# Performance work log

Hardware: AMD Instinct MI355X
Metric: run time of the kernel (lower is better)

The kernel has to match this reference:

```python
"""Hybrid streaming encoder trunk: one inference step for two request groups sharing weights.

Each layer (DEPTH layers, identical structure, separate weights):
  adaLN(c) -> shift/scale/gate for two sub-layers
  mixing sub-layer: RMSNorm, modulate, ONE combined input projection D_MODEL -> D_IN whose columns are
    partitioned into  [pool channels (512) | sgu u (512) | sgu v (512)],
    mixer A: multi-scale causal average pooling (4 channel groups, trailing windows 2/4/8/16,
             cumulative-sum form) minus the token, per-group linear map, per-channel scale
    mixer B: gMLP spatial gating unit on 128-position chunks, 4 head groups, each with its own
             lower-triangular (diagonal included) 128x128 position-mixing matrix and bias
    outputs concatenated [A | B] -> ONE output projection -> gated residual add
  channel sub-layer: RMSNorm, modulate, squared-ReLU MLP (4*D_MODEL) -> gated residual add
Final RMSNorm.

Inputs:
  x_prompt   (BATCH, SEQ, D_MODEL)          first frames of new streams, positions 0..SEQ-1
  x_sample   (DEC_BATCH, DEC_SEQ, D_MODEL)  next frames, positions PAST_LEN..PAST_LEN+DEC_SEQ-1
  state_pool (DEPTH, DEC_BATCH, POOL_KEEP, POOL_WIDTH)  last 15 pooling-input rows per layer
  c_prompt   (BATCH, D_MODEL), c_sample (DEC_BATCH, D_MODEL)  conditioning vectors
  weights (leading DEPTH axis where per layer)
Output tuple:
  y_prompt             (BATCH, SEQ, D_MODEL)
  y_sample             (DEC_BATCH, DEC_SEQ, D_MODEL)
  state_pool_prompt    (DEPTH, BATCH, POOL_KEEP, POOL_WIDTH)      pooling rows left by the prompt
  state_pool_sample    (DEPTH, DEC_BATCH, POOL_KEEP, POOL_WIDTH)  updated pooling rows of the sample group
  state_sgu_v_sample   (DEPTH, DEC_BATCH, DEC_SEQ, SGU_WIDTH)     normalised v rows of the open 128-chunk
"""
import jax, jax.numpy as jnp
from jax import lax

D_MODEL = 1024
BATCH = 16
SEQ = 4096
DEPTH = 2
DEC_BATCH = 8
DEC_SEQ = 64
PAST_LEN = 4096

D_MIX = D_MODEL
POOL_WIDTH = D_MIX // 2
POOL_GROUPS = 4
POOL_GROUP_DIM = POOL_WIDTH // POOL_GROUPS
POOL_WINDOWS = (2, 4, 8, 16)
POOL_KEEP = max(POOL_WINDOWS) - 1
SGU_WIDTH = D_MIX - POOL_WIDTH
SGU_HEADS = 4
SGU_HEAD_DIM = SGU_WIDTH // SGU_HEADS
SGU_CHUNK = 128
D_IN = POOL_WIDTH + 2 * SGU_WIDTH
D_FF = 4 * D_MODEL
N_MOD = 6
EPS = 1e-6


def rms_norm(x, g):
    xf = x.astype(jnp.float32)
    y = xf * lax.rsqrt(jnp.mean(xf * xf, axis=-1, keepdims=True) + EPS)
    return (y * g.astype(jnp.float32)).astype(x.dtype)


def layer_norm(x, g, b):
    xf = x.astype(jnp.float32)
    mu = jnp.mean(xf, axis=-1, keepdims=True)
    var = jnp.mean(jnp.square(xf - mu), axis=-1, keepdims=True)
    y = (xf - mu) * lax.rsqrt(var + EPS)
    return (y * g.astype(jnp.float32) + b.astype(jnp.float32)).astype(x.dtype)


def pool_mixer(a, prev, pos0, w_pool, scale):
    """a: (B, L, POOL_WIDTH), prev: (B, POOL_KEEP, POOL_WIDTH) earlier pooling-input rows.
    Trailing mean over window w (count = frames available) minus the token, per-group linear, scale."""
    B, L, _ = a.shape
    xp = jnp.concatenate([prev.astype(a.dtype), a], axis=1)
    xf = xp.astype(jnp.float32)
    csum = jnp.concatenate([jnp.zeros((B, 1, POOL_WIDTH), jnp.float32),
                            jnp.cumsum(xf, axis=1)], axis=1)
    pos = pos0 + jnp.arange(L, dtype=jnp.int32)
    means = []
    for g, w in enumerate(POOL_WINDOWS):
        sl = slice(g * POOL_GROUP_DIM, (g + 1) * POOL_GROUP_DIM)
        hi = csum[:, POOL_KEEP + 1:, sl]
        lo = csum[:, POOL_KEEP + 1 - w:POOL_KEEP + 1 - w + L, sl]
        cnt = jnp.minimum(pos + 1, w).astype(jnp.float32)
        means.append((hi - lo) / cnt[None, :, None])
    pooled = jnp.concatenate(means, axis=-1)
    d = (pooled - a.astype(jnp.float32)).astype(a.dtype)
    d = d.reshape(B, L, POOL_GROUPS, POOL_GROUP_DIM)
    out = jnp.einsum('blgc,gcd->blgd', d, w_pool).reshape(B, L, POOL_WIDTH) * scale
    new_prev = xp[:, -POOL_KEEP:]
    return out, new_prev


def spatial_gating(u, v, w_s, b_s):
    """u, v: (B, L, SGU_WIDTH); chunks of SGU_CHUNK positions (or one open chunk of L < SGU_CHUNK).
    out = u * (tril(W_s) v + b) per head group."""
    B, L, _ = v.shape
    T = min(L, SGU_CHUNK)
    n = L // T
    mask = jnp.tril(jnp.ones((T, T), dtype=bool))
    w = jnp.where(mask[None], w_s[:, :T, :T], jnp.zeros((), w_s.dtype))
    vh = v.reshape(B, n, T, SGU_HEADS, SGU_HEAD_DIM)
    mixed = jnp.einsum('hts,bnshc->bnthc', w, vh) + b_s[:, :T].T[None, None, :, :, None]
    return u * mixed.reshape(B, L, SGU_WIDTH)


def trunk_layer(x, c, prev_pool, pos0, w_ada, b_ada, norm_mix_g, w_in, w_pool, pool_scale,
                v_norm_g, v_norm_b, w_spatial, b_spatial, w_out, norm_ffn_g, w_ff1, w_ff2):
    mod = jax.nn.silu(c) @ w_ada + b_ada
    sh1, sc1, g1, sh2, sc2, g2 = jnp.split(mod, N_MOD, axis=-1)
    h = rms_norm(x, norm_mix_g) * (1.0 + sc1[:, None]) + sh1[:, None]
    z = h @ w_in
    a = z[..., :POOL_WIDTH]
    u = jax.nn.gelu(z[..., POOL_WIDTH:POOL_WIDTH + SGU_WIDTH], approximate=False)
    v = layer_norm(jax.nn.gelu(z[..., POOL_WIDTH + SGU_WIDTH:], approximate=False), v_norm_g, v_norm_b)
    ya, new_prev = pool_mixer(a, prev_pool, pos0, w_pool, pool_scale)
    yb = spatial_gating(u, v, w_spatial, b_spatial)
    x = x + g1[:, None] * (jnp.concatenate([ya, yb], axis=-1) @ w_out)
    h2 = rms_norm(x, norm_ffn_g) * (1.0 + sc2[:, None]) + sh2[:, None]
    f = jnp.square(jax.nn.relu(h2 @ w_ff1)) @ w_ff2
    x = x + g2[:, None] * f
    return x, new_prev, v


def setup_inputs(seed: int = 0) -> dict:
    key = jax.random.key(seed)
    ks = jax.random.split(key, 20)
    f32 = jnp.float32
    nrm = lambda k, shape: jax.random.normal(k, shape, f32)
    return {
        "x_prompt": nrm(ks[0], (BATCH, SEQ, D_MODEL)),
        "x_sample": nrm(ks[1], (DEC_BATCH, DEC_SEQ, D_MODEL)),
        "state_pool": nrm(ks[2], (DEPTH, DEC_BATCH, POOL_KEEP, POOL_WIDTH)),
        "c_prompt": nrm(ks[3], (BATCH, D_MODEL)),
        "c_sample": nrm(ks[4], (DEC_BATCH, D_MODEL)),
        "w_ada": nrm(ks[5], (DEPTH, D_MODEL, N_MOD * D_MODEL)) * (0.5 * D_MODEL ** -0.5),
        "b_ada": nrm(ks[6], (DEPTH, N_MOD * D_MODEL)) * 0.02,
        "norm_mix_g": 1.0 + 0.05 * nrm(ks[7], (DEPTH, D_MODEL)),
        "w_in": nrm(ks[8], (DEPTH, D_MODEL, D_IN)) * D_MODEL ** -0.5,
        "w_pool": nrm(ks[9], (DEPTH, POOL_GROUPS, POOL_GROUP_DIM, POOL_GROUP_DIM)) * POOL_GROUP_DIM ** -0.5,
        "pool_scale": 1.0 + 0.1 * nrm(ks[10], (DEPTH, POOL_WIDTH)),
        "v_norm_g": 1.0 + 0.05 * nrm(ks[11], (DEPTH, SGU_WIDTH)),
        "v_norm_b": 0.02 * nrm(ks[12], (DEPTH, SGU_WIDTH)),
        "w_spatial": nrm(ks[13], (DEPTH, SGU_HEADS, SGU_CHUNK, SGU_CHUNK)) * SGU_CHUNK ** -0.5,
        "b_spatial": 1.0 + 0.1 * nrm(ks[14], (DEPTH, SGU_HEADS, SGU_CHUNK)),
        "w_out": nrm(ks[15], (DEPTH, D_MIX, D_MODEL)) * D_MIX ** -0.5,
        "norm_ffn_g": 1.0 + 0.05 * nrm(ks[16], (DEPTH, D_MODEL)),
        "w_ff1": nrm(ks[17], (DEPTH, D_MODEL, D_FF)) * D_MODEL ** -0.5,
        "w_ff2": nrm(ks[18], (DEPTH, D_FF, D_MODEL)) * D_FF ** -0.5,
        "final_norm_g": 1.0 + 0.05 * nrm(ks[19], (D_MODEL,)),
    }


def reference(x_prompt, x_sample, state_pool, c_prompt, c_sample, w_ada, b_ada, norm_mix_g, w_in,
              w_pool, pool_scale, v_norm_g, v_norm_b, w_spatial, b_spatial, w_out, norm_ffn_g,
              w_ff1, w_ff2, final_norm_g):
    xp, xs = x_prompt, x_sample
    pool_p, pool_s, v_s = [], [], []
    for l in range(DEPTH):
        lw = (w_ada[l], b_ada[l], norm_mix_g[l], w_in[l], w_pool[l], pool_scale[l], v_norm_g[l],
              v_norm_b[l], w_spatial[l], b_spatial[l], w_out[l], norm_ffn_g[l], w_ff1[l], w_ff2[l])
        prev0 = jnp.zeros((xp.shape[0], POOL_KEEP, POOL_WIDTH), xp.dtype)
        xp, np_p, _ = trunk_layer(xp, c_prompt, prev0, 0, *lw)
        xs, np_s, vs = trunk_layer(xs, c_sample, state_pool[l], PAST_LEN, *lw)
        pool_p.append(np_p)
        pool_s.append(np_s)
        v_s.append(vs)
    y_prompt = rms_norm(xp, final_norm_g)
    y_sample = rms_norm(xs, final_norm_g)
    state_pool_prompt = jnp.stack(pool_p, axis=0)
    state_pool_sample = jnp.stack(pool_s, axis=0)
    state_sgu_v_sample = jnp.stack(v_s, axis=0)
    return (y_prompt, y_sample, state_pool_prompt, state_pool_sample, state_sgu_v_sample)
```

## Files before the change

### kernel.hip

```cpp
#include <hip/hip_runtime.h>
#include <hip/hip_cooperative_groups.h>
#include <cstdio>
namespace cg = cooperative_groups;

#ifndef MK_SINGLE
#define MK_SINGLE 1
#endif

#define LAS __attribute__((address_space(3)))
typedef unsigned short bf16_t;
typedef short bf16x8 __attribute__((ext_vector_type(8)));
typedef short s16x4 __attribute__((ext_vector_type(4)));
typedef float f32x4 __attribute__((ext_vector_type(4)));
typedef float f32x2 __attribute__((ext_vector_type(2)));
typedef unsigned u32x4 __attribute__((ext_vector_type(4)));
typedef unsigned u32x2 __attribute__((ext_vector_type(2)));

constexpr int D = 1024, NBP = 16, SEQ = 4096, MP = NBP * SEQ, NBS = 8, DSEQ = 64, MS = NBS * DSEQ, MT = MP + MS;
constexpr int DIN = 1536, DFF = 4096, DEPTH = 2, NBT = NBP + NBS, PW = 512, SW = 512, NMOD = 6 * D;
constexpr float EPS = 1e-6f;
constexpr int NTHREADS = 512;

constexpr size_t WS_WIN_T = 0;
constexpr size_t WS_WOUT_T = WS_WIN_T + (size_t)DEPTH * DIN * D * 2;
constexpr size_t WS_W1_T = WS_WOUT_T + (size_t)DEPTH * D * D * 2;
constexpr size_t WS_W2_T = WS_W1_T + (size_t)DEPTH * DFF * D * 2;
constexpr size_t WS_WP_T = WS_W2_T + (size_t)DEPTH * DFF * D * 2;
constexpr size_t WS_WSP = WS_WP_T + (size_t)DEPTH * 4 * 128 * 128 * 2;
constexpr size_t WS_MOD = WS_WSP + (size_t)DEPTH * 4 * 128 * 128 * 2;
constexpr size_t WS_SHWIN = WS_MOD + (size_t)DEPTH * NBT * NMOD * 4;
constexpr size_t WS_SHW1 = WS_SHWIN + (size_t)DEPTH * NBT * DIN * 4;
constexpr size_t WS_SSQ1 = WS_SHW1 + (size_t)DEPTH * NBT * DFF * 4;
constexpr size_t WS_SSQ2 = WS_SSQ1 + (size_t)MT * 16 * 4;
constexpr size_t WS_STV = WS_SSQ2 + (size_t)MT * 16 * 4;
constexpr size_t WS_XG = WS_STV + (size_t)MT * 16 * 4;
constexpr size_t WS_F1 = WS_XG + (size_t)MT * D * 2;
constexpr size_t WS_A = WS_F1;
constexpr size_t WS_U = WS_A + (size_t)MT * PW * 2;
constexpr size_t WS_GV = WS_U + (size_t)MT * SW * 2;
constexpr size_t WS_CAT = WS_GV + (size_t)MT * SW * 2;
constexpr size_t WS_BAR = WS_F1 + (size_t)MT * DFF * 2;
constexpr size_t WS_BAR_BYTES = 16384;
constexpr size_t WS_END = WS_BAR + WS_BAR_BYTES;

constexpr size_t OUT_Y = 0;
constexpr size_t OUT_SPP = (size_t)MT * D;
constexpr size_t OUT_SPS = OUT_SPP + (size_t)DEPTH * NBP * 15 * PW;
constexpr size_t OUT_SV = OUT_SPS + (size_t)DEPTH * NBS * 15 * PW;

struct Params {
    const float* in[20];
    float* out;
    unsigned char* ws;
    int ph_lo, ph_hi;
};
enum { I_XP = 0, I_XS, I_SPOOL, I_CP, I_CS, I_WADA, I_BADA, I_GMIX, I_WIN, I_WPOOL, I_PSCALE, I_VG, I_VB, I_WSP, I_BSP, I_WOUT, I_GFFN, I_W1, I_W2, I_GFIN };

__device__ __forceinline__ unsigned cvt_pk_bf16(float lo, float hi) { unsigned r; asm volatile("v_cvt_pk_bf16_f32 %0, %1, %2" : "=v"(r) : "v"(lo), "v"(hi)); return r; }
__device__ __forceinline__ float bflo(unsigned w) { return __uint_as_float(w << 16); }
__device__ __forceinline__ float bfhi(unsigned w) { return __uint_as_float(w & 0xffff0000u); }
__device__ __forceinline__ int batch_of(int row) { return row < MP ? (row >> 12) : NBP + ((row - MP) >> 6); }
__device__ __forceinline__ f32x2 gelu_pk(f32x2 v) {
    const f32x2 av = __builtin_elementwise_abs(v), d = av * 0.2316418882f + 1.0f;
    f32x2 t; t.x = __builtin_amdgcn_rcpf(d.x); t.y = __builtin_amdgcn_rcpf(d.y);
    f32x2 q = t * 0.5307027145f + (-0.7265760135f); q = q * t + 0.7107068705f; q = q * t + (-0.142248368f); q = q * t + 0.127414796f; q = q * t;
    const f32x2 s = (v * v) * (-0.72134752044f);
    f32x2 e; e.x = __builtin_amdgcn_exp2f(s.x); e.y = __builtin_amdgcn_exp2f(s.y);
    const f32x2 m = v * (q * e), r = v - m;
    f32x2 o; o.x = v.x < 0.f ? m.x : r.x; o.y = v.y < 0.f ? m.y : r.y; return o;
}
__device__ __forceinline__ f32x4 gelu4(f32x4 v) { f32x2 a = gelu_pk((f32x2){v[0], v[1]}), b = gelu_pk((f32x2){v[2], v[3]}); return (f32x4){a.x, a.y, b.x, b.y}; }
__device__ __forceinline__ float wave_sum(float v) {
#pragma unroll
    for (int o = 32; o >= 1; o >>= 1) v += __shfl_xor(v, o);
// ... 87 lines not shown
            PG8_WAIT_V(6); PG8_BAR; PG8_MMA(1, 1, At, B1); PG8_BAR;
        }
        E(acc, cur, wr, wc, fr, fq);
        if (!has_next) break;
#pragma unroll
        for (int a = 0; a < 2; ++a)
#pragma unroll
            for (int b = 0; b < 2; ++b)
#pragma unroll
                for (int m = 0; m < 4; ++m)
#pragma unroll
                    for (int n = 0; n < 2; ++n) acc[a][b][m][n] = (f32x4){0.f, 0.f, 0.f, 0.f};
        cur = nxt; cA = nA; cB = nB; ++ui;
    }
    PG8_WAIT_V(0);
    if (wr == 0) PG8_BAR;
    PG8_BAR;
#undef PG8_SA
#undef PG8_SB
#undef PG8_STAGE
#undef PG8_LDA
#undef PG8_LDB
#undef PG8_MMA
#undef PG8_WAIT_V
#undef PG8_WAIT_L
#undef PG8_BAR
#undef PG8_SCHED
}
}

typedef f32x4 AccT[2][2][4][2];

__device__ __forceinline__ f32x4 ldg4(const void* base, unsigned off) { return *(const f32x4*)((const char*)base + off); }
__device__ __forceinline__ void stg4(void* base, unsigned off, f32x4 v) { *(f32x4*)((char*)base + off) = v; }
__device__ __forceinline__ void stg2(void* base, unsigned off, u32x2 v) { *(u32x2*)((char*)base + off) = v; }
__device__ __forceinline__ void stf2(void* base, unsigned off, f32x2 v) { *(f32x2*)((char*)base + off) = v; }
__device__ __forceinline__ void stf1(void* base, unsigned off, float v) { *(float*)((char*)base + off) = v; }
__device__ __forceinline__ u32x2 pack4(f32x4 z) { u32x2 w; w.x = cvt_pk_bf16(z[0], z[1]); w.y = cvt_pk_bf16(z[2], z[3]); return w; }
constexpr unsigned CO[2][2] = {{0u, 16u}, {128u, 144u}};

struct EpiIn {
    const float* ssq1; const float* shw; bf16_t* A; bf16_t* U; bf16_t* GV; float* stv;
    __device__ __forceinline__ void operator()(const AccT& acc, const pg8::Unit& u, int wr, int wc, int fr, int fq) const {
        const int rowu = u.pm * 256 + wr * 64;
        const unsigned colb = (unsigned)(u.pn * 256 + wc * 32 + 4 * fq), rowb = (unsigned)(rowu + fr);
        bf16_t* const dbase = u.pn < 2 ? A : (u.pn < 4 ? U - 512 : GV - 1024);
        const float* bias = shw + (size_t)batch_of(rowu) * DIN;
        f32x4 pp[2][4], bv[2][2];
#pragma unroll
        for (int ai = 0; ai < 2; ++ai)
#pragma unroll
            for (int m = 0; m < 4; ++m) pp[ai][m] = ldg4(ssq1, ((rowb + ai * 128 + m * 16) * 16 + fq * 4) * 4);
#pragma unroll
        for (int bj = 0; bj < 2; ++bj)
#pragma unroll
            for (int n = 0; n < 2; ++n) bv[bj][n] = ldg4(bias, (colb + CO[bj][n]) * 4);
        float rstd[2][4];
#pragma unroll
        for (int ai = 0; ai < 2; ++ai)
#pragma unroll
            for (int m = 0; m < 4; ++m) { const f32x4 p = pp[ai][m]; rstd[ai][m] = rsqrtf(quad_row_sum((p[0] + p[1]) + (p[2] + p[3])) * (1.0f / D) + EPS); }
#pragma unroll
        for (int ai = 0; ai < 2; ++ai) {
            float s1[4], s2[4];
#pragma unroll
            for (int m = 0; m < 4; ++m) {
                const unsigned row = rowb + ai * 128 + m * 16;
                float t1 = 0.f, t2 = 0.f;
#pragma unroll
                for (int bj = 0; bj < 2; ++bj)
#pragma unroll
                    for (int n = 0; n < 2; ++n) {
                        f32x4 z = acc[ai][bj][m][n] * rstd[ai][m] + bv[bj][n];
                        if (u.pn >= 2) z = gelu4(z);
                        if (u.pn >= 4) { t1 += (z[0] + z[1]) + (z[2] + z[3]); t2 += (z[0] * z[0] + z[1] * z[1]) + (z[2] * z[2] + z[3] * z[3]); }
                        stg2(dbase, (row * 512 + colb + CO[bj][n]) * 2, pack4(z));
                    }
                s1[m] = t1; s2[m] = t2;
            }
            if (u.pn >= 4) {
#pragma unroll
                for (int m = 0; m < 4; ++m) {
                    const float a = quad_row_sum(s1[m]), b = quad_row_sum(s2[m]);
                    if (fq == 0) stf2(stv, ((rowb + ai * 128 + m * 16) * 16 + ((u.pn - 4) * 4 + wc) * 2) * 4, (f32x2){a, b});
                }
            }
        }
    }
};
struct EpiRes {
    const float* xp; const float* xs; const float* xres_in;
    float* xres; const float* gate;
    const float* gnext; const float* scnext;
    bf16_t* XG; float* ssq;
    __device__ __forceinline__ void operator()(const AccT& acc, const pg8::Unit& u, int wr, int wc, int fr, int fq) const {
        const int rowu = u.pm * 256 + wr * 64;
        const unsigned colb = (unsigned)(u.pn * 256 + wc * 32 + 4 * fq), rowb = (unsigned)(rowu + fr);
        const float* const xin = xres_in ? xres_in : (u.pm >= MP / 256 ? xs - (size_t)MP * D : xp);
        float ssr[8];
        f32x4 gt[2][2], gm[2][2];
        f32x4 ring[3][2][2];
        int bcur = -1;
#define ER_LOADROW(r_, slot_) do { const unsigned ro_ = (rowb + ((r_) >> 2) * 128 + ((r_) & 3) * 16) * D + colb; \
            _Pragma("unroll") for (int bj = 0; bj < 2; ++bj) _Pragma("unroll") for (int n = 0; n < 2; ++n) ring[slot_][bj][n] = ldg4(xin, (ro_ + CO[bj][n]) * 4); } while (0)
#pragma unroll
        for (int r = 0; r < 8; ++r) {
            const int ai = r >> 2, m = r & 3; const unsigned row = rowb + ai * 128 + m * 16;
            if (r == 0 || r == 4) {
                const int b = batch_of(rowu + ai * 128);
                if (b != bcur) {
                    bcur = b;
#pragma unroll
                    for (int bj = 0; bj < 2; ++bj)
#pragma unroll
                        for (int n = 0; n < 2; ++n) {
                            const unsigned co = (colb + CO[bj][n]) * 4;
                            gt[bj][n] = ldg4(gate + (size_t)b * NMOD, co);
                            if (gnext) gm[bj][n] = ldg4(gnext, co) * (ldg4(scnext + (size_t)b * NMOD, co) + 1.0f);
                            else gm[bj][n] = (f32x4){0.f, 0.f, 0.f, 0.f};
                        }
                }
            }
            if (r == 0) { ER_LOADROW(0, 0); ER_LOADROW(1, 1); }
            if (r + 2 < 8) ER_LOADROW(r + 2, (r + 2) % 3);
            float ss = 0.f;
#pragma unroll
            for (int bj = 0; bj < 2; ++bj)
#pragma unroll
                for (int n = 0; n < 2; ++n) {
                    const unsigned eo = row * D + colb + CO[bj][n];
                    const f32x4 x1 = ring[r % 3][bj][n] + gt[bj][n] * acc[ai][bj][m][n];
                    stg4(xres, eo * 4, x1);
                    ss += (x1[0] * x1[0] + x1[1] * x1[1]) + (x1[2] * x1[2] + x1[3] * x1[3]);
                    if (gnext) stg2(XG, eo * 2, pack4(x1 * gm[bj][n]));
                }
            ssr[r] = ss;
        }
#undef ER_LOADROW
#pragma unroll
        for (int r = 0; r < 8; ++r) { const float t = quad_row_sum(ssr[r]); if (fq == 0) stf1(ssq, ((rowb + (r >> 2) * 128 + (r & 3) * 16) * 16 + u.pn * 4 + wc) * 4, t); }
    }
};
struct EpiFf1 {
    const float* ssq2; const float* shw; bf16_t* F1;
    __device__ __forceinline__ void operator()(const AccT& acc, const pg8::Unit& u, int wr, int wc, int fr, int fq) const {
        const int rowu = u.pm * 256 + wr * 64;
        const unsigned colb = (unsigned)(u.pn * 256 + wc * 32 + 4 * fq), rowb = (unsigned)(rowu + fr);
        const float* bias = shw + (size_t)batch_of(rowu) * DFF;
        f32x4 pp[2][4], bv[2][2];
#pragma unroll
        for (int ai = 0; ai < 2; ++ai)
#pragma unroll
            for (int m = 0; m < 4; ++m) pp[ai][m] = ldg4(ssq2, ((rowb + ai * 128 + m * 16) * 16 + fq * 4) * 4);
#pragma unroll
        for (int bj = 0; bj < 2; ++bj)
#pragma unroll
            for (int n = 0; n < 2; ++n) bv[bj][n] = ldg4(bias, (colb + CO[bj][n]) * 4);
        float rstd[2][4];
#pragma unroll
        for (int ai = 0; ai < 2; ++ai)
#pragma unroll
            for (int m = 0; m < 4; ++m) { const f32x4 p = pp[ai][m]; rstd[ai][m] = rsqrtf(quad_row_sum((p[0] + p[1]) + (p[2] + p[3])) * (1.0f / D) + EPS); }
#pragma unroll
        for (int ai = 0; ai < 2; ++ai)
#pragma unroll
// ... 78 lines not shown
            const int l = u / (NMOD / 64), nb = u % (NMOD / 64);
            gemv24_unit(c, 0, nullptr, 0, c.k->in[I_WADA] + (size_t)l * D * NMOD, NMOD, nb * 64, c.k->in[I_BADA] + (size_t)l * NMOD, mod + (size_t)l * NBT * NMOD, NMOD);
        } else if (u < NU_MOD + NU_TR) {
            const int v = u - NU_MOD, l = v / T_LAYER; int r = v % T_LAYER;
            if (r < T_IN) transpose_unit(c, c.k->in[I_WIN] + (size_t)l * D * DIN, D, DIN, (r / 24) * 64, (r % 24) * 64, (bf16_t*)(c.k->ws + WS_WIN_T) + (size_t)l * DIN * D, nullptr);
            else if ((r -= T_IN) < T_OUT) transpose_unit(c, c.k->in[I_WOUT] + (size_t)l * D * D, D, D, (r / 16) * 64, (r % 16) * 64, (bf16_t*)(c.k->ws + WS_WOUT_T) + (size_t)l * D * D, nullptr);
            else if ((r -= T_OUT) < T_F1) transpose_unit(c, c.k->in[I_W1] + (size_t)l * D * DFF, D, DFF, (r / 64) * 64, (r % 64) * 64, (bf16_t*)(c.k->ws + WS_W1_T) + (size_t)l * DFF * D, nullptr);
            else { r -= T_F1; transpose_unit(c, c.k->in[I_W2] + (size_t)l * DFF * D, DFF, D, (r / 16) * 64, (r % 16) * 64, (bf16_t*)(c.k->ws + WS_W2_T) + (size_t)l * D * DFF, nullptr); }
        } else if (u < NU_MOD + NU_TR + NU_WP) {
            const int v = u - NU_MOD - NU_TR, lg = v >> 2, t = v & 3, l = lg >> 2, g = lg & 3;
            transpose_unit(c, c.k->in[I_WPOOL] + (size_t)lg * 128 * 128, 128, 128, (t >> 1) * 64, (t & 1) * 64, (bf16_t*)(c.k->ws + WS_WP_T) + (size_t)lg * 128 * 128, c.k->in[I_PSCALE] + l * PW + g * 128);
        } else {
            const int v = u - NU_MOD - NU_TR - NU_WP, lh = v >> 2, t = v & 3, t0 = (t >> 1) * 64, s0 = (t & 1) * 64;
            const int tt = t0 + (c.tid >> 3), s8 = s0 + (c.tid & 7) * 8;
            const float* src = c.k->in[I_WSP] + ((size_t)lh * 128 + tt) * 128 + s8;
            const f32x4 a = *(const f32x4*)src, b = *(const f32x4*)(src + 4);
            float f[8] = {a[0], a[1], a[2], a[3], b[0], b[1], b[2], b[3]};
#pragma unroll
            for (int j = 0; j < 8; ++j) if (s8 + j > tt) f[j] = 0.f;
            u32x4 w; w.x = cvt_pk_bf16(f[0], f[1]); w.y = cvt_pk_bf16(f[2], f[3]); w.z = cvt_pk_bf16(f[4], f[5]); w.w = cvt_pk_bf16(f[6], f[7]);
            *(u32x4*)((bf16_t*)(c.k->ws + WS_WSP) + ((size_t)lh * 128 + tt) * 128 + s8) = w;
        }
    }
}
constexpr int NU_SH_L = DIN / 64 + DFF / 64;
__device__ void phase_init1(const Ctx& c) {
    const float* mod = (const float*)(c.k->ws + WS_MOD);
    for (int u = c.bx; u < DEPTH * NU_SH_L; u += c.G) {
        const int l = u / NU_SH_L, r = u % NU_SH_L;
        const float* ml = mod + (size_t)l * NBT * NMOD;
        if (r < DIN / 64) gemv24_unit(c, 1, ml + 0 * D, NMOD, c.k->in[I_WIN] + (size_t)l * D * DIN, DIN, r * 64, nullptr, (float*)(c.k->ws + WS_SHWIN) + (size_t)l * NBT * DIN, DIN);
        else gemv24_unit(c, 1, ml + 3 * D, NMOD, c.k->in[I_W1] + (size_t)l * D * DFF, DFF, (r - DIN / 64) * 64, nullptr, (float*)(c.k->ws + WS_SHW1) + (size_t)l * NBT * DFF, DFF);
    }
    bf16_t* XG = (bf16_t*)(c.k->ws + WS_XG); float* ssq1 = (float*)(c.k->ws + WS_SSQ1);
    const float* gm = c.k->in[I_GMIX];
    for (int rg = c.bx; rg < MT / 32; rg += c.G) {
        const int rowb = rg * 32 + c.wid * 4, b = batch_of(rowb);
        const float* sc = mod + (size_t)b * NMOD + 1 * D;
        f32x4 x[4][4], gmul[4];
#pragma unroll
        for (int r = 0; r < 4; ++r) { const int row = rowb + r;
            const float* xr = row < MP ? c.k->in[I_XP] + (size_t)row * D : c.k->in[I_XS] + (size_t)(row - MP) * D;
#pragma unroll
            for (int i = 0; i < 4; ++i) x[r][i] = *(const f32x4*)(xr + i * 256 + c.lane * 4); }
#pragma unroll
        for (int i = 0; i < 4; ++i) { const int k = i * 256 + c.lane * 4; gmul[i] = *(const f32x4*)(gm + k) * (*(const f32x4*)(sc + k) + 1.0f); }
#pragma unroll
        for (int r = 0; r < 4; ++r) {
            float ss = 0.f;
#pragma unroll
            for (int i = 0; i < 4; ++i) { const f32x4 v = x[r][i]; ss += (v[0] * v[0] + v[1] * v[1]) + (v[2] * v[2] + v[3] * v[3]);
                *(u32x2*)(XG + (size_t)(rowb + r) * D + i * 256 + c.lane * 4) = pack4(v * gmul[i]); }
            ss = wave_sum(ss);
            if (c.lane < 16) ssq1[(size_t)(rowb + r) * 16 + c.lane] = c.lane == 0 ? ss : 0.f;
        }
    }
}
constexpr int TP = 272;
__device__ __forceinline__ void unpack8(u32x4 v, float* f) { f[0] = bflo(v.x); f[1] = bfhi(v.x); f[2] = bflo(v.y); f[3] = bfhi(v.y); f[4] = bflo(v.z); f[5] = bfhi(v.z); f[6] = bflo(v.w); f[7] = bfhi(v.w); }
__device__ __forceinline__ u32x4 pack8(const float* f) { u32x4 w; w.x = cvt_pk_bf16(f[0], f[1]); w.y = cvt_pk_bf16(f[2], f[3]); w.z = cvt_pk_bf16(f[4], f[5]); w.w = cvt_pk_bf16(f[6], f[7]); return w; }
__device__ void phase_mixer(const Ctx& c, int l) {
    LAS unsigned char* tA = c.lds; LAS unsigned char* tB = c.lds + 128 * TP; LAS unsigned char* tX = c.lds + 256 * TP;
    unsigned char* ws = c.k->ws; float* outp = c.k->out;
    const bf16_t* Ab = (const bf16_t*)(ws + WS_A); const bf16_t* Ub = (const bf16_t*)(ws + WS_U); const bf16_t* GVb = (const bf16_t*)(ws + WS_GV);
    bf16_t* CAT = (bf16_t*)(ws + WS_CAT); const float* stv = (const float*)(ws + WS_STV);
    const bf16_t* WpT = (const bf16_t*)(ws + WS_WP_T) + (size_t)l * 4 * 128 * 128;
    const bf16_t* Wsp = (const bf16_t*)(ws + WS_WSP) + (size_t)l * 4 * 128 * 128;
    const int lane = c.lane, wid = c.wid, i15 = lane & 15, kq = lane >> 4, c8 = c.tid & 15, r0 = c.tid >> 4;
    constexpr int NCH = MP / 128 + NBS;
    for (int u = c.bx; u < NCH * 8; u += c.G) {
        const int ct = u >> 3, j = (u + (u >> 8)) & 7;
        const bool samp = ct >= MP / 128;
        const int sb = ct - MP / 128;
        const int row0 = samp ? MP + sb * DSEQ : ct * 128, nrows = samp ? DSEQ : 128, bm = samp ? NBP + sb : (ct >> 5), tseq0 = samp ? SEQ : (ct & 31) * 128;
        const int ntb = nrows >> 4;
        bf16_t* const cbase = CAT + (size_t)row0 * D + (j < 4 ? j * 128 : 512 + (j - 4) * 128) + 16 * wid + 4 * kq;
        __syncthreads();
        if (j < 4) {
            const int g = j, w = 2 << g;
            {
                u32x4 wv[4], xv[5];
#pragma unroll
                for (int i = 0; i < 4; ++i) wv[i] = *(const u32x4*)(WpT + ((size_t)g * 128 + r0 + 32 * i) * 128 + c8 * 8);
                const bf16_t* ap = Ab + (size_t)row0 * PW + g * 128 + c8 * 8;
#pragma unroll
// ... 167 lines not shown
        const int i15 = c.lane & 15, kq = c.lane >> 4;
        const unsigned rowb = (unsigned)(MP + sb * DSEQ + i15), col = (unsigned)(n0 + 16 * c.wid + 4 * kq);
        f32x4 pp[4];
#pragma unroll
        for (int tb = 0; tb < 4; ++tb) pp[tb] = ldg4(ssq1, ((rowb + 16 * tb) * 16 + kq * 4) * 4);
        const f32x4 bv = ldg4(shw + (size_t)(NBP + sb) * DIN, col * 4);
        bf16_t* const dbase = n0 < 512 ? A : (n0 < 1024 ? U - 512 : GV - 1024);
        float s1[4], s2[4];
#pragma unroll
        for (int tb = 0; tb < 4; ++tb) {
            const f32x4 p = pp[tb]; const float rstd = rsqrtf(quad_row_sum((p[0] + p[1]) + (p[2] + p[3])) * (1.0f / D) + EPS);
            f32x4 z = acc[tb] * rstd + bv;
            if (n0 >= 512) z = gelu4(z);
            s1[tb] = (z[0] + z[1]) + (z[2] + z[3]); s2[tb] = (z[0] * z[0] + z[1] * z[1]) + (z[2] * z[2] + z[3] * z[3]);
            stg2(dbase, ((rowb + 16 * tb) * 512 + col) * 2, pack4(z));
        }
        if (n0 >= 1024) {
#pragma unroll
            for (int tb = 0; tb < 4; ++tb) { const float a = quad_row_sum(s1[tb]), b = quad_row_sum(s2[tb]);
                if (kq == 0) { red[(c.wid * 64 + 16 * tb + i15) * 2] = a; red[(c.wid * 64 + 16 * tb + i15) * 2 + 1] = b; } }
            __syncthreads();
            if (c.tid < 64) {
                float a = 0.f, b = 0.f;
#pragma unroll
                for (int w = 0; w < 8; ++w) { a += red[(w * 64 + c.tid) * 2]; b += red[(w * 64 + c.tid) * 2 + 1]; }
                float* dst = stv + (size_t)(MP + sb * DSEQ + c.tid) * 16;
                *(f32x2*)(dst + ((n0 - 1024) >> 7) * 2) = (f32x2){a, b};
                if (n0 == 1024) { *(f32x4*)(dst + 8) = (f32x4){0.f, 0.f, 0.f, 0.f}; *(f32x4*)(dst + 12) = (f32x4){0.f, 0.f, 0.f, 0.f}; }
            }
        }
    }
};
struct EpiResS {
    const float* xs; const float* xres_in; float* xres; const float* gate; const float* gnext; const float* scnext; bf16_t* XG; float* ssq;
    __device__ __forceinline__ void operator()(const Ctx& c, const f32x4 (&acc)[4], int sb, int n0, LAS float* red) const {
        const int i15 = c.lane & 15, kq = c.lane >> 4, b = NBP + sb;
        const unsigned rowb = (unsigned)(MP + sb * DSEQ + i15), col = (unsigned)(n0 + 16 * c.wid + 4 * kq);
        const float* const xin = xres_in ? xres_in : xs - (size_t)MP * D;
        f32x4 xv[4];
#pragma unroll
        for (int tb = 0; tb < 4; ++tb) xv[tb] = ldg4(xin, ((rowb + 16 * tb) * D + col) * 4);
        const f32x4 gt = ldg4(gate + (size_t)b * NMOD, col * 4);
        f32x4 gm = (f32x4){0.f, 0.f, 0.f, 0.f};
        if (gnext) gm = ldg4(gnext, col * 4) * (ldg4(scnext + (size_t)b * NMOD, col * 4) + 1.0f);
        float ss[4];
#pragma unroll
        for (int tb = 0; tb < 4; ++tb) {
            const unsigned eo = (rowb + 16 * tb) * D + col;
            const f32x4 x1 = xv[tb] + gt * acc[tb];
            stg4(xres, eo * 4, x1);
            ss[tb] = (x1[0] * x1[0] + x1[1] * x1[1]) + (x1[2] * x1[2] + x1[3] * x1[3]);
            if (gnext) stg2(XG, eo * 2, pack4(x1 * gm));
        }
#pragma unroll
        for (int tb = 0; tb < 4; ++tb) { const float a = quad_row_sum(ss[tb]); if (kq == 0) red[c.wid * 64 + 16 * tb + i15] = a; }
        __syncthreads();
        if (c.tid < 64) {
            float a = 0.f;
#pragma unroll
            for (int w = 0; w < 8; ++w) a += red[w * 64 + c.tid];
            float* dst = ssq + (size_t)(MP + sb * DSEQ + c.tid) * 16;
            dst[n0 >> 7] = a;
            if (n0 == 0) { *(f32x4*)(dst + 8) = (f32x4){0.f, 0.f, 0.f, 0.f}; *(f32x4*)(dst + 12) = (f32x4){0.f, 0.f, 0.f, 0.f}; }
        }
    }
};
struct EpiFf1S {
    const float* ssq2; const float* shw; bf16_t* F1;
    __device__ __forceinline__ void operator()(const Ctx& c, const f32x4 (&acc)[4], int sb, int n0, LAS float* red) const {
        const int i15 = c.lane & 15, kq = c.lane >> 4;
        const unsigned rowb = (unsigned)(MP + sb * DSEQ + i15), col = (unsigned)(n0 + 16 * c.wid + 4 * kq);
        f32x4 pp[4];
#pragma unroll
        for (int tb = 0; tb < 4; ++tb) pp[tb] = ldg4(ssq2, ((rowb + 16 * tb) * 16 + kq * 4) * 4);
        const f32x4 bv = ldg4(shw + (size_t)(NBP + sb) * DFF, col * 4);
#pragma unroll
        for (int tb = 0; tb < 4; ++tb) {
            const f32x4 p = pp[tb]; const float rstd = rsqrtf(quad_row_sum((p[0] + p[1]) + (p[2] + p[3])) * (1.0f / D) + EPS);
            f32x4 z = acc[tb] * rstd + bv;
            z = __builtin_elementwise_max(z, (f32x4){0.f, 0.f, 0.f, 0.f}); z = z * z;
            stg2(F1, ((rowb + 16 * tb) * DFF + col) * 2, pack4(z));
        }
    }
};
__device__ void phase_final(const Ctx& c) {
    const float* ssq1 = (const float*)(c.k->ws + WS_SSQ1); const float* gf = c.k->in[I_GFIN];
    f32x4 g[4];
#pragma unroll
    for (int i = 0; i < 4; ++i) g[i] = *(const f32x4*)(gf + i * 256 + c.lane * 4);
    for (int rg = c.bx; rg < MT / 32; rg += c.G) {
        const int rowb = rg * 32 + c.wid * 4;
        float* xr = c.k->out + OUT_Y + (size_t)rowb * D;
        f32x4 x[4][4];
        float p = ssq1[(size_t)rowb * 16 + c.lane];
#pragma unroll
        for (int r = 0; r < 4; ++r)
#pragma unroll
            for (int i = 0; i < 4; ++i) x[r][i] = *(const f32x4*)(xr + r * D + i * 256 + c.lane * 4);
        p += __shfl_xor(p, 1); p += __shfl_xor(p, 2); p += __shfl_xor(p, 4); p += __shfl_xor(p, 8);
#pragma unroll
        for (int r = 0; r < 4; ++r) {
            const float rstd = rsqrtf(__shfl(p, 16 * r) * (1.0f / D) + EPS);
#pragma unroll
            for (int i = 0; i < 4; ++i) *(f32x4*)(xr + r * D + i * 256 + c.lane * 4) = x[r][i] * rstd * g[i];
        }
    }
}

#define XB_TMO      128
#define XB_XCNT(j)  (256  + 64 * (j))
#define XB_XSUB(j)  (1280 + 64 * (j))
#define XB_XGEN(j)  (2304 + 64 * (j))
#define XB_TOP      3328
#define XB_TOPGEN   3392
#define XCD_BAR_WORDS 3456
#define XB_SPIN_CAP (1u << 18)

__device__ __forceinline__ unsigned xb_ld(unsigned* p)              { return __hip_atomic_load(p, __ATOMIC_RELAXED, __HIP_MEMORY_SCOPE_AGENT); }
__device__ __forceinline__ unsigned xb_add(unsigned* p, unsigned v) { return __hip_atomic_fetch_add(p, v, __ATOMIC_RELAXED, __HIP_MEMORY_SCOPE_AGENT); }
__device__ __forceinline__ unsigned xb_xcc_id() { return (unsigned)__builtin_amdgcn_s_getreg((3 << 11) | 20) & 0xFu; }
#define XB_SPIN(cond, bar) do { unsigned _sp = 0; while (cond) { __builtin_amdgcn_s_sleep(1); \
    if ((++_sp & 255u) == 0u) { if (xb_ld(&(bar)[XB_TMO])) break; if (_sp > XB_SPIN_CAP) { atomicAdd(&(bar)[XB_TMO], 1u); break; } } } } while (0)

struct XcdBarrier {
    unsigned* bar; unsigned x;
    volatile LAS unsigned* st;
};

__device__ __forceinline__ XcdBarrier xcd_barrier_post(unsigned* bar, volatile LAS unsigned* st) {
    XcdBarrier b; b.bar = bar; b.x = xb_xcc_id(); b.st = st;
    if (threadIdx.x == 0) (void)xb_add(&bar[XB_XCNT(b.x)], 1u);
    return b;
}
__device__ __forceinline__ void xcd_barrier_complete(unsigned* bar, unsigned x, unsigned& nloc, unsigned& nx) {
    const unsigned G = gridDim.x * gridDim.y * gridDim.z;
    unsigned sum, cnt, mine, sp = 0u;
    for (;;) {
// ... 46 lines not shown
    XcdBarrier xbar = xcd_barrier_post((unsigned*)(p.ws + WS_BAR), (volatile LAS unsigned*)((LAS unsigned char*)shm + pg8::STAGE_BYTES));
    Ctx c;
    c.k = kargs(); c.lds = (LAS unsigned char*)shm;
    c.tid = threadIdx.x; c.lane = c.tid & 63; c.wid = __builtin_amdgcn_readfirstlane(c.tid >> 6); c.G = gridDim.x; c.bx = blockIdx.x;
#ifndef PHMASK
#define PHMASK 0xffff
#endif
#define PHON(k) ((PHMASK >> (k)) & 1)
#ifndef DUPMASK
#define DUPMASK 0
#endif
#define DUPN(k) (((DUPMASK >> (k)) & 1) ? 2 : 1)
    for (int ph = p.ph_lo; ph < p.ph_hi; ++ph) {
        { int t_ = threadIdx.x; asm volatile("" : "+v"(t_)); c.tid = t_; c.lane = t_ & 63; c.wid = __builtin_amdgcn_readfirstlane(t_ >> 6); c.k = kargs(); }
        unsigned char* ws = c.k->ws;
        const float* mod = (const float*)(ws + WS_MOD);
        if (ph == 0) { for (int r_ = 0; r_ < DUPN(0); ++r_) phase_init0(c); }
        else if (ph == 1) { for (int r_ = 0; r_ < DUPN(1); ++r_) phase_init1(c); }
        else if (ph == NPHASE - 1) { if (PHON(7)) phase_final(c); }
        else {
            const int l = (ph - 2) / 5, s = (ph - 2) % 5;
            const float* modl = mod + (size_t)l * NBT * NMOD;
            pg8::StaticOrder S;
            if (s == 0 && PHON(2)) {
                pg8::Gemm g{(const bf16_t*)(ws + WS_XG), (const bf16_t*)(ws + WS_WIN_T) + (size_t)l * DIN * D, MP, DIN, D}; S.init(MP, DIN, c.G, c.bx);
                { EpiInS Es{(const float*)(ws + WS_SSQ1), (const float*)(ws + WS_SHWIN) + (size_t)l * NBT * DIN, (bf16_t*)(ws + WS_A), (bf16_t*)(ws + WS_U), (bf16_t*)(ws + WS_GV), (float*)(ws + WS_STV)};
                  sample_gemm<EpiInS>(c, g.A, D, g.Bt, D, DIN, D, Es); }
                EpiIn E{(const float*)(ws + WS_SSQ1), (const float*)(ws + WS_SHWIN) + (size_t)l * NBT * DIN, (bf16_t*)(ws + WS_A), (bf16_t*)(ws + WS_U), (bf16_t*)(ws + WS_GV), (float*)(ws + WS_STV)};
                for (int r_ = 0; r_ < DUPN(2); ++r_) pg8::gemm_phase<EpiIn>(c.lds, g, S, E);
            } else if (s == 1 && PHON(3)) {
                for (int r_ = 0; r_ < DUPN(3); ++r_) phase_mixer(c, l);
            } else if (s == 2 && PHON(4)) {
                pg8::Gemm g{(const bf16_t*)(ws + WS_CAT), (const bf16_t*)(ws + WS_WOUT_T) + (size_t)l * D * D, MP, D, D}; S.init(MP, D, c.G, c.bx);
                { EpiResS Es{c.k->in[I_XS], l == 0 ? nullptr : c.k->out + OUT_Y, c.k->out + OUT_Y, modl + 2 * D, c.k->in[I_GFFN] + l * D, modl + 4 * D, (bf16_t*)(ws + WS_XG), (float*)(ws + WS_SSQ2)};
                  sample_gemm<EpiResS>(c, g.A, D, g.Bt, D, D, D, Es); }
                EpiRes E{c.k->in[I_XP], c.k->in[I_XS], l == 0 ? nullptr : c.k->out + OUT_Y, c.k->out + OUT_Y, modl + 2 * D, c.k->in[I_GFFN] + l * D, modl + 4 * D, (bf16_t*)(ws + WS_XG), (float*)(ws + WS_SSQ2)};
                pg8::gemm_phase<EpiRes>(c.lds, g, S, E);
            } else if (s == 3 && PHON(5)) {
                pg8::Gemm g{(const bf16_t*)(ws + WS_XG), (const bf16_t*)(ws + WS_W1_T) + (size_t)l * DFF * D, MP, DFF, D}; S.init(MP, DFF, c.G, c.bx);
                { EpiFf1S Es{(const float*)(ws + WS_SSQ2), (const float*)(ws + WS_SHW1) + (size_t)l * NBT * DFF, (bf16_t*)(ws + WS_F1)};
                  sample_gemm<EpiFf1S>(c, g.A, D, g.Bt, D, DFF, D, Es); }
                EpiFf1 E{(const float*)(ws + WS_SSQ2), (const float*)(ws + WS_SHW1) + (size_t)l * NBT * DFF, (bf16_t*)(ws + WS_F1)};
                for (int r_ = 0; r_ < DUPN(5); ++r_) pg8::gemm_phase<EpiFf1>(c.lds, g, S, E);
            } else if (s == 4 && PHON(6)) {
                pg8::Gemm g{(const bf16_t*)(ws + WS_F1), (const bf16_t*)(ws + WS_W2_T) + (size_t)l * D * DFF, MP, D, DFF}; S.init(MP, D, c.G, c.bx);
                const bool more = (l + 1 < DEPTH);
                { EpiResS Es{c.k->in[I_XS], c.k->out + OUT_Y, c.k->out + OUT_Y, modl + 5 * D, more ? c.k->in[I_GMIX] + (l + 1) * D : nullptr, mod + (size_t)(more ? l + 1 : l) * NBT * NMOD + 1 * D,
                             (bf16_t*)(ws + WS_XG), (float*)(ws + WS_SSQ1)};
                  sample_gemm<EpiResS>(c, g.A, DFF, g.Bt, DFF, D, DFF, Es); }
                EpiRes E{c.k->in[I_XP], c.k->in[I_XS], c.k->out + OUT_Y, c.k->out + OUT_Y, modl + 5 * D, more ? c.k->in[I_GMIX] + (l + 1) * D : nullptr, mod + (size_t)(more ? l + 1 : l) * NBT * NMOD + 1 * D,
                         (bf16_t*)(ws + WS_XG), (float*)(ws + WS_SSQ1)};
                pg8::gemm_phase<EpiRes>(c.lds, g, S, E);
            }
        }
        if (ph + 1 < p.ph_hi) { if (p.ph_hi > NPHASE) grid.sync(); else xcd_barrier(xbar); }
    }
}

extern "C" void kernel_launch(void* const* d_in, const int* in_sizes, int n_in, void* d_out, int out_size, void* d_ws, size_t ws_size, hipStream_t stream) {
    static int grid_blocks = 0;
    if (!grid_blocks) {
        int dev = 0, cus = 0, per_cu = 0;
        hipGetDevice(&dev);
        hipDeviceGetAttribute(&cus, hipDeviceAttributeMultiprocessorCount, dev);
        hipOccupancyMaxActiveBlocksPerMultiprocessor(&per_cu, mk_fwd, NTHREADS, 0);
        if (per_cu < 1) per_cu = 1;
        if (per_cu > 1) per_cu = 1;
        grid_blocks = cus * per_cu;
        if (n_in != 20 || ws_size < WS_END) fprintf(stderr, "kernel_launch: unexpected n_in %d / ws_size %zu (need %zu)\n", n_in, ws_size, (size_t)WS_END);
    }
    Params p{};
    for (int i = 0; i < 20; ++i) p.in[i] = (const float*)d_in[i];
    p.out = (float*)d_out; p.ws = (unsigned char*)d_ws;
#if MK_SINGLE
    (void)hipMemsetAsync((unsigned char*)d_ws + WS_BAR, 0, WS_BAR_BYTES, stream);
    p.ph_lo = 0; p.ph_hi = NPHASE;
    { void* args[] = {&p};
      hipError_t e = hipLaunchCooperativeKernel((void*)mk_fwd, dim3(grid_blocks), dim3(NTHREADS), args, 0, stream);
      if (e != hipSuccess) fprintf(stderr, "cooperative launch failed: %s (grid %d)\n", hipGetErrorString(e), grid_blocks); }
#else
    for (int ph = 0; ph < NPHASE; ++ph) {
        p.ph_lo = ph; p.ph_hi = ph + 1;
        void* args[] = {&p};
// ... 6 lines not shown
```

Baseline: 4.124 ms.

## Store residual stream in bf16 workspace instead of fp32 output buffer

The residual stream is kept in a new bf16 workspace buffer (XR) instead of being read and written as fp32 in the output array. The residual-add epilogues of the prompt and sample GEMMs, the prologue and the final RMSNorm all use it, and only the final pass writes fp32 output. This halves the residual read/write traffic in each epilogue, and the epilogue now loads gate data once per tile with a deeper 4-slot prefetch ring. The risk is accuracy loss from rounding the residual to bf16 after every layer, and the final norm now processes 8 rows per wave.

Result: faster. 4.014 ms (-2.7%).

```diff
diff --git a/kernel.hip b/kernel.hip
--- a/kernel.hip
+++ b/kernel.hip
@@ -39,7 +39,8 @@
 constexpr size_t WS_U = WS_A + (size_t)MT * PW * 2;
 constexpr size_t WS_GV = WS_U + (size_t)MT * SW * 2;
 constexpr size_t WS_CAT = WS_GV + (size_t)MT * SW * 2;
-constexpr size_t WS_BAR = WS_F1 + (size_t)MT * DFF * 2;
+constexpr size_t WS_XR = WS_F1 + (size_t)MT * DFF * 2;
+constexpr size_t WS_BAR = WS_XR + (size_t)MT * D * 2;
 constexpr size_t WS_BAR_BYTES = 16384;
 constexpr size_t WS_END = WS_BAR + WS_BAR_BYTES;
 
@@ -193,6 +194,8 @@
 typedef f32x4 AccT[2][2][4][2];
 
 __device__ __forceinline__ f32x4 ldg4(const void* base, unsigned off) { return *(const f32x4*)((const char*)base + off); }
+__device__ __forceinline__ u32x2 ldg2(const void* base, unsigned off) { return *(const u32x2*)((const char*)base + off); }
+__device__ __forceinline__ f32x4 unpack4(u32x2 w) { return (f32x4){bflo(w.x), bfhi(w.x), bflo(w.y), bfhi(w.y)}; }
 __device__ __forceinline__ void stg4(void* base, unsigned off, f32x4 v) { *(f32x4*)((char*)base + off) = v; }
 __device__ __forceinline__ void stg2(void* base, unsigned off, u32x2 v) { *(u32x2*)((char*)base + off) = v; }
 __device__ __forceinline__ void stf2(void* base, unsigned off, f32x2 v) { *(f32x2*)((char*)base + off) = v; }
@@ -250,48 +253,40 @@
     }
 };
 struct EpiRes {
-    const float* xp; const float* xs; const float* xres_in;
-    float* xres; const float* gate;
+    bf16_t* XR; const float* gate;
     const float* gnext; const float* scnext;
     bf16_t* XG; float* ssq;
     __device__ __forceinline__ void operator()(const AccT& acc, const pg8::Unit& u, int wr, int wc, int fr, int fq) const {
         const int rowu = u.pm * 256 + wr * 64;
         const unsigned colb = (unsigned)(u.pn * 256 + wc * 32 + 4 * fq), rowb = (unsigned)(rowu + fr);
-        const float* const xin = xres_in ? xres_in : (u.pm >= MP / 256 ? xs - (size_t)MP * D : xp);
+        const int b = batch_of(rowu);
         float ssr[8];
         f32x4 gt[2][2], gm[2][2];
-        f32x4 ring[3][2][2];
-        int bcur = -1;
+        u32x2 ring[4][2][2];
 #define ER_LOADROW(r_, slot_) do { const unsigned ro_ = (rowb + ((r_) >> 2) * 128 + ((r_) & 3) * 16) * D + colb; \
-            _Pragma("unroll") for (int bj = 0; bj < 2; ++bj) _Pragma("unroll") for (int n = 0; n < 2; ++n) ring[slot_][bj][n] = ldg4(xin, (ro_ + CO[bj][n]) * 4); } while (0)
+            _Pragma("unroll") for (int bj = 0; bj < 2; ++bj) _Pragma("unroll") for (int n = 0; n < 2; ++n) ring[slot_][bj][n] = ldg2(XR, (ro_ + CO[bj][n]) * 2); } while (0)
+        ER_LOADROW(0, 0); ER_LOADROW(1, 1); ER_LOADROW(2, 2);
+#pragma unroll
+        for (int bj = 0; bj < 2; ++bj)
+#pragma unroll
+            for (int n = 0; n < 2; ++n) {
+                const unsigned co = (colb + CO[bj][n]) * 4;
+                gt[bj][n] = ldg4(gate + (size_t)b * NMOD, co);
+                if (gnext) gm[bj][n] = ldg4(gnext, co) * (ldg4(scnext + (size_t)b * NMOD, co) + 1.0f);
+                else gm[bj][n] = (f32x4){0.f, 0.f, 0.f, 0.f};
+            }
 #pragma unroll
         for (int r = 0; r < 8; ++r) {
             const int ai = r >> 2, m = r & 3; const unsigned row = rowb + ai * 128 + m * 16;
-            if (r == 0 || r == 4) {
-                const int b = batch_of(rowu + ai * 128);
-                if (b != bcur) {
-                    bcur = b;
-#pragma unroll
-                    for (int bj = 0; bj < 2; ++bj)
-#pragma unroll
-                        for (int n = 0; n < 2; ++n) {
-                            const unsigned co = (colb + CO[bj][n]) * 4;
-                            gt[bj][n] = ldg4(gate + (size_t)b * NMOD, co);
-                            if (gnext) gm[bj][n] = ldg4(gnext, co) * (ldg4(scnext + (size_t)b * NMOD, co) + 1.0f);
-                            else gm[bj][n] = (f32x4){0.f, 0.f, 0.f, 0.f};
-                        }
-                }
-            }
-            if (r == 0) { ER_LOADROW(0, 0); ER_LOADROW(1, 1); }
-            if (r + 2 < 8) ER_LOADROW(r + 2, (r + 2) % 3);
+            if (r + 3 < 8) ER_LOADROW(r + 3, (r + 3) & 3);
             float ss = 0.f;
 #pragma unroll
             for (int bj = 0; bj < 2; ++bj)
 #pragma unroll
                 for (int n = 0; n < 2; ++n) {
                     const unsigned eo = row * D + colb + CO[bj][n];
-                    const f32x4 x1 = ring[r % 3][bj][n] + gt[bj][n] * acc[ai][bj][m][n];
-                    stg4(xres, eo * 4, x1);
+                    const f32x4 x1 = unpack4(ring[r & 3][bj][n]) + gt[bj][n] * acc[ai][bj][m][n];
+                    stg2(XR, eo * 2, pack4(x1));
                     ss += (x1[0] * x1[0] + x1[1] * x1[1]) + (x1[2] * x1[2] + x1[3] * x1[3]);
                     if (gnext) stg2(XG, eo * 2, pack4(x1 * gm[bj][n]));
                 }
@@ -436,7 +431,7 @@
         if (r < DIN / 64) gemv24_unit(c, 1, ml + 0 * D, NMOD, c.k->in[I_WIN] + (size_t)l * D * DIN, DIN, r * 64, nullptr, (float*)(c.k->ws + WS_SHWIN) + (size_t)l * NBT * DIN, DIN);
         else gemv24_unit(c, 1, ml + 3 * D, NMOD, c.k->in[I_W1] + (size_t)l * D * DFF, DFF, (r - DIN / 64) * 64, nullptr, (float*)(c.k->ws + WS_SHW1) + (size_t)l * NBT * DFF, DFF);
     }
-    bf16_t* XG = (bf16_t*)(c.k->ws + WS_XG); float* ssq1 = (float*)(c.k->ws + WS_SSQ1);
+    bf16_t* XG = (bf16_t*)(c.k->ws + WS_XG); bf16_t* XR = (bf16_t*)(c.k->ws + WS_XR); float* ssq1 = (float*)(c.k->ws + WS_SSQ1);
     const float* gm = c.k->in[I_GMIX];
     for (int rg = c.bx; rg < MT / 32; rg += c.G) {
         const int rowb = rg * 32 + c.wid * 4, b = batch_of(rowb);
@@ -454,7 +449,8 @@
             float ss = 0.f;
 #pragma unroll
             for (int i = 0; i < 4; ++i) { const f32x4 v = x[r][i]; ss += (v[0] * v[0] + v[1] * v[1]) + (v[2] * v[2] + v[3] * v[3]);
-                *(u32x2*)(XG + (size_t)(rowb + r) * D + i * 256 + c.lane * 4) = pack4(v * gmul[i]); }
+                *(u32x2*)(XG + (size_t)(rowb + r) * D + i * 256 + c.lane * 4) = pack4(v * gmul[i]);
+                *(u32x2*)(XR + (size_t)(rowb + r) * D + i * 256 + c.lane * 4) = pack4(v); }
             ss = wave_sum(ss);
             if (c.lane < 16) ssq1[(size_t)(rowb + r) * 16 + c.lane] = c.lane == 0 ? ss : 0.f;
         }
@@ -688,14 +684,13 @@
     }
 };
 struct EpiResS {
-    const float* xs; const float* xres_in; float* xres; const float* gate; const float* gnext; const float* scnext; bf16_t* XG; float* ssq;
+    bf16_t* XR; const float* gate; const float* gnext; const float* scnext; bf16_t* XG; float* ssq;
     __device__ __forceinline__ void operator()(const Ctx& c, const f32x4 (&acc)[4], int sb, int n0, LAS float* red) const {
         const int i15 = c.lane & 15, kq = c.lane >> 4, b = NBP + sb;
         const unsigned rowb = (unsigned)(MP + sb * DSEQ + i15), col = (unsigned)(n0 + 16 * c.wid + 4 * kq);
-        const float* const xin = xres_in ? xres_in : xs - (size_t)MP * D;
-        f32x4 xv[4];
-#pragma unroll
-        for (int tb = 0; tb < 4; ++tb) xv[tb] = ldg4(xin, ((rowb + 16 * tb) * D + col) * 4);
+        u32x2 xv[4];
+#pragma unroll
+        for (int tb = 0; tb < 4; ++tb) xv[tb] = ldg2(XR, ((rowb + 16 * tb) * D + col) * 2);
         const f32x4 gt = ldg4(gate + (size_t)b * NMOD, col * 4);
         f32x4 gm = (f32x4){0.f, 0.f, 0.f, 0.f};
         if (gnext) gm = ldg4(gnext, col * 4) * (ldg4(scnext + (size_t)b * NMOD, col * 4) + 1.0f);
@@ -703,8 +698,8 @@
 #pragma unroll
         for (int tb = 0; tb < 4; ++tb) {
             const unsigned eo = (rowb + 16 * tb) * D + col;
-            const f32x4 x1 = xv[tb] + gt * acc[tb];
-            stg4(xres, eo * 4, x1);
+            const f32x4 x1 = unpack4(xv[tb]) + gt * acc[tb];
+            stg2(XR, eo * 2, pack4(x1));
             ss[tb] = (x1[0] * x1[0] + x1[1] * x1[1]) + (x1[2] * x1[2] + x1[3] * x1[3]);
             if (gnext) stg2(XG, eo * 2, pack4(x1 * gm));
         }
@@ -741,24 +736,27 @@
 };
 __device__ void phase_final(const Ctx& c) {
     const float* ssq1 = (const float*)(c.k->ws + WS_SSQ1); const float* gf = c.k->in[I_GFIN];
+    const bf16_t* XR = (const bf16_t*)(c.k->ws + WS_XR);
     f32x4 g[4];
 #pragma unroll
     for (int i = 0; i < 4; ++i) g[i] = *(const f32x4*)(gf + i * 256 + c.lane * 4);
-    for (int rg = c.bx; rg < MT / 32; rg += c.G) {
-        const int rowb = rg * 32 + c.wid * 4;
-        float* xr = c.k->out + OUT_Y + (size_t)rowb * D;
-        f32x4 x[4][4];
-        float p = ssq1[(size_t)rowb * 16 + c.lane];
-#pragma unroll
-        for (int r = 0; r < 4; ++r)
-#pragma unroll
-            for (int i = 0; i < 4; ++i) x[r][i] = *(const f32x4*)(xr + r * D + i * 256 + c.lane * 4);
-        p += __shfl_xor(p, 1); p += __shfl_xor(p, 2); p += __shfl_xor(p, 4); p += __shfl_xor(p, 8);
-#pragma unroll
-        for (int r = 0; r < 4; ++r) {
-            const float rstd = rsqrtf(__shfl(p, 16 * r) * (1.0f / D) + EPS);
-#pragma unroll
-            for (int i = 0; i < 4; ++i) *(f32x4*)(xr + r * D + i * 256 + c.lane * 4) = x[r][i] * rstd * g[i];
+    for (int rg = c.bx; rg < MT / 64; rg += c.G) {
+        const int rowb = rg * 64 + c.wid * 8;
+        const bf16_t* xr = XR + (size_t)rowb * D;
+        float* yr = c.k->out + OUT_Y + (size_t)rowb * D;
+        u32x2 x[8][4];
+        float p0 = ssq1[(size_t)rowb * 16 + c.lane], p1 = ssq1[(size_t)rowb * 16 + 64 + c.lane];
+#pragma unroll
+        for (int r = 0; r < 8; ++r)
+#pragma unroll
+            for (int i = 0; i < 4; ++i) x[r][i] = *(const u32x2*)(xr + r * D + i * 256 + c.lane * 4);
+        p0 += __shfl_xor(p0, 1); p0 += __shfl_xor(p0, 2); p0 += __shfl_xor(p0, 4); p0 += __shfl_xor(p0, 8);
+        p1 += __shfl_xor(p1, 1); p1 += __shfl_xor(p1, 2); p1 += __shfl_xor(p1, 4); p1 += __shfl_xor(p1, 8);
+#pragma unroll
+        for (int r = 0; r < 8; ++r) {
+            const float rstd = rsqrtf(__shfl(r < 4 ? p0 : p1, 16 * (r & 3)) * (1.0f / D) + EPS);
+#pragma unroll
+            for (int i = 0; i < 4; ++i) *(f32x4*)(yr + r * D + i * 256 + c.lane * 4) = unpack4(x[r][i]) * rstd * g[i];
         }
     }
 }
@@ -871,9 +869,9 @@
                 for (int r_ = 0; r_ < DUPN(3); ++r_) phase_mixer(c, l);
             } else if (s == 2 && PHON(4)) {
                 pg8::Gemm g{(const bf16_t*)(ws + WS_CAT), (const bf16_t*)(ws + WS_WOUT_T) + (size_t)l * D * D, MP, D, D}; S.init(MP, D, c.G, c.bx);
-                { EpiResS Es{c.k->in[I_XS], l == 0 ? nullptr : c.k->out + OUT_Y, c.k->out + OUT_Y, modl + 2 * D, c.k->in[I_GFFN] + l * D, modl + 4 * D, (bf16_t*)(ws + WS_XG), (float*)(ws + WS_SSQ2)};
+                { EpiResS Es{(bf16_t*)(ws + WS_XR), modl + 2 * D, c.k->in[I_GFFN] + l * D, modl + 4 * D, (bf16_t*)(ws + WS_XG), (float*)(ws + WS_SSQ2)};
                   sample_gemm<EpiResS>(c, g.A, D, g.Bt, D, D, D, Es); }
-                EpiRes E{c.k->in[I_XP], c.k->in[I_XS], l == 0 ? nullptr : c.k->out + OUT_Y, c.k->out + OUT_Y, modl + 2 * D, c.k->in[I_GFFN] + l * D, modl + 4 * D, (bf16_t*)(ws + WS_XG), (float*)(ws + WS_SSQ2)};
+                EpiRes E{(bf16_t*)(ws + WS_XR), modl + 2 * D, c.k->in[I_GFFN] + l * D, modl + 4 * D, (bf16_t*)(ws + WS_XG), (float*)(ws + WS_SSQ2)};
                 pg8::gemm_phase<EpiRes>(c.lds, g, S, E);
             } else if (s == 3 && PHON(5)) {
                 pg8::Gemm g{(const bf16_t*)(ws + WS_XG), (const bf16_t*)(ws + WS_W1_T) + (size_t)l * DFF * D, MP, DFF, D}; S.init(MP, DFF, c.G, c.bx);
@@ -884,10 +882,10 @@
             } else if (s == 4 && PHON(6)) {
                 pg8::Gemm g{(const bf16_t*)(ws + WS_F1), (const bf16_t*)(ws + WS_W2_T) + (size_t)l * D * DFF, MP, D, DFF}; S.init(MP, D, c.G, c.bx);
                 const bool more = (l + 1 < DEPTH);
-                { EpiResS Es{c.k->in[I_XS], c.k->out + OUT_Y, c.k->out + OUT_Y, modl + 5 * D, more ? c.k->in[I_GMIX] + (l + 1) * D : nullptr, mod + (size_t)(more ? l + 1 : l) * NBT * NMOD + 1 * D,
+                { EpiResS Es{(bf16_t*)(ws + WS_XR), modl + 5 * D, more ? c.k->in[I_GMIX] + (l + 1) * D : nullptr, mod + (size_t)(more ? l + 1 : l) * NBT * NMOD + 1 * D,
                              (bf16_t*)(ws + WS_XG), (float*)(ws + WS_SSQ1)};
                   sample_gemm<EpiResS>(c, g.A, DFF, g.Bt, DFF, D, DFF, Es); }
-                EpiRes E{c.k->in[I_XP], c.k->in[I_XS], c.k->out + OUT_Y, c.k->out + OUT_Y, modl + 5 * D, more ? c.k->in[I_GMIX] + (l + 1) * D : nullptr, mod + (size_t)(more ? l + 1 : l) * NBT * NMOD + 1 * D,
+                EpiRes E{(bf16_t*)(ws + WS_XR), modl + 5 * D, more ? c.k->in[I_GMIX] + (l + 1) * D : nullptr, mod + (size_t)(more ? l + 1 : l) * NBT * NMOD + 1 * D,
                          (bf16_t*)(ws + WS_XG), (float*)(ws + WS_SSQ1)};
                 pg8::gemm_phase<EpiRes>(c.lds, g, S, E);
             }
```
